# Kernel tuning notes

Measured on AMD Instinct MI355X. Metric: run time of the kernel, lower is better.

## Reference

```python
import math
import jax, jax.numpy as jnp
from jax import lax
import numpy as np

D_MODEL = 4096
BATCH = 8
SEQ = 2048
DEPTH = 2
DEC_BATCH = 4
DEC_SEQ = 4096

MIX_WIDTH = D_MODEL
GROUP_WIDTH = MIX_WIDTH // 4
HEAD_DIM = 128
DA_HEADS = GROUP_WIDTH // HEAD_DIM
DA_PATTERNS = ((128, 1), (512, 4), (2048, 16))
DA_QBLK = 64
ROPE_THETA = 500000.0
ROPE_DIMS = HEAD_DIM // 4
GQA_HEADS = GROUP_WIDTH // HEAD_DIM
GQA_KV_HEADS = GQA_HEADS // 4
GQA_QBLK = 128
AXIAL_THETA = 10000.0
GRID_W = 64
HY_CH = GROUP_WIDTH
HY_ORDER = 2
HY_SHORT = 3
HY_EMB = 33
HY_BANDS = (HY_EMB - 1) // 2
HY_FILTER_W = 64
HY_MIN_DECAY = 3.07
HY_MAX_DECAY = 15.35
ML_HEADS = 4
ML_HEAD_DIM = GROUP_WIDTH // ML_HEADS
ML_CHUNK = 64
FF_DIM = -(-8 * D_MODEL // (3 * 256)) * 256
EPS = 1e-6
IN_SPLIT_SIZES = (GROUP_WIDTH, GROUP_WIDTH, GROUP_WIDTH,
                  GQA_HEADS * HEAD_DIM, GQA_KV_HEADS * HEAD_DIM, GQA_KV_HEADS * HEAD_DIM,
                  (HY_ORDER + 1) * HY_CH,
                  GROUP_WIDTH, GROUP_WIDTH, GROUP_WIDTH, GROUP_WIDTH, 4 * ML_HEADS)
N_IN = sum(IN_SPLIT_SIZES)


F32 = jnp.float32


def rmsnorm(x, g):
    xf = x.astype(F32)
    y = xf * lax.rsqrt(jnp.mean(xf * xf, axis=-1, keepdims=True) + EPS)
    return (y * g.astype(F32)).astype(x.dtype)


def rope_tables(pos, dims, theta):
    inv = jnp.float32(theta) ** (-jnp.arange(0, dims, 2, dtype=F32) / dims)
    ang = pos[:, None] * inv[None, :]
    return jnp.cos(ang), jnp.sin(ang)


def apply_rope(x, cos, sin):
    xf = x.astype(F32)
    x1, x2 = jnp.split(xf, 2, axis=-1)
    c = cos[:, None, :]
    s = sin[:, None, :]
    return jnp.concatenate([x1 * c - x2 * s, x2 * c + x1 * s], axis=-1).astype(x.dtype)


def partial_rope(x, cos, sin):
    return jnp.concatenate([apply_rope(x[..., :ROPE_DIMS], cos, sin), x[..., ROPE_DIMS:]], axis=-1)


def axial_rope(x, cos_r, sin_r, cos_c, sin_c):
    half = HEAD_DIM // 2
    return jnp.concatenate([apply_rope(x[..., :half], cos_r, sin_r),
                            apply_rope(x[..., half:], cos_c, sin_c)], axis=-1)


def dilated_window_attention(q, k, v):
    B, L, H, Dh = q.shape
    nblk = L // DA_QBLK
    scale = Dh ** -0.5
    q_blocks = jnp.moveaxis(q.reshape(B, nblk, DA_QBLK, H, Dh), 1, 0)

    def one_block(args):
        qb, bi = args
        tq = bi * DA_QBLK + jnp.arange(DA_QBLK)
        ms, dens, nums = [], [], []
        for window, dil in DA_PATTERNS:
            half = window // dil // 2
            offs = jnp.arange(-half, half + 1) * dil
            idx = tq[:, None] + offs[None, :]
            valid = (idx >= 0) & (idx < L)
            idx = jnp.clip(idx, 0, L - 1)
            kg = k[:, idx]
            vg = v[:, idx]
            s = jnp.einsum('bqhd,bqkhd->bhqk', qb, kg, preferred_element_type=F32) * scale
            s = jnp.where(valid[None, None], s, -jnp.inf)
            m = jnp.max(s, axis=-1)
            p = jnp.exp(s - m[..., None])
            ms.append(m)
            dens.append(jnp.sum(p, axis=-1))
            nums.append(jnp.einsum('bhqk,bqkhd->bhqd', p.astype(v.dtype), vg,
                                   preferred_element_type=F32))
        m_all = jnp.stack(ms)
        w = jnp.exp(m_all - jnp.max(m_all, axis=0))
        den = jnp.sum(w * jnp.stack(dens), axis=0)
        num = jnp.sum(w[..., None] * jnp.stack(nums), axis=0)
        return (num / den[..., None]).astype(q.dtype)

    out = lax.map(one_block, (q_blocks, jnp.arange(nblk)))
    return out.transpose(1, 0, 3, 2, 4).reshape(B, L, H * Dh)


def gqa_attention(q, k, v):
    B, L, Hq, Dh = q.shape
    Hkv = k.shape[2]
    G = Hq // Hkv
    nblk = L // GQA_QBLK
    scale = Dh ** -0.5
    q_blocks = jnp.moveaxis(q.reshape(B, nblk, GQA_QBLK, Hkv, G, Dh), 1, 0)

    def one_block(qb):
        s = jnp.einsum('bqhgd,bkhd->bhgqk', qb, k, preferred_element_type=F32) * scale
        p = jax.nn.softmax(s, axis=-1)
        return jnp.einsum('bhgqk,bkhd->bqhgd', p.astype(v.dtype), v).astype(q.dtype)

    out = lax.map(one_block, q_blocks)
    return jnp.moveaxis(out, 0, 1).reshape(B, L, Hq * Dh)


def short_conv(u, w, b):
    pad = HY_SHORT // 2
    L = u.shape[1]
    up = jnp.pad(u, ((0, 0), (pad, pad), (0, 0)))
    y = b
    for j in range(HY_SHORT):
        y = y + up[:, j:j + L] * w[j]
    return y


def hyena_filters(L, w1, b1, fr1, w2, b2, fr2, w3, decay):
    n = jnp.arange(L, dtype=F32)
    t = n / (L - 1)
    f = jnp.linspace(1e-4, HY_BANDS - 1, HY_BANDS, dtype=F32)
    ang = (2.0 * math.pi / L) * n[:, None] * f[None, :]
    z = jnp.concatenate([t[:, None], jnp.cos(ang), -jnp.sin(ang)], axis=-1)
    h = jnp.sin(fr1.astype(F32) * (z @ w1.astype(F32) + b1.astype(F32)))
    h = jnp.sin(fr2.astype(F32) * (h @ w2.astype(F32) + b2.astype(F32)))
    h = h @ w3.astype(F32)
    r = jnp.abs(n - L // 2) / (L // 2)
    h = h * jnp.exp(-r[:, None] * decay.astype(F32)[None, :])
    return h.reshape(L, HY_ORDER, HY_CH)


def centred_fftconv(u, h):
    L = u.shape[1]
    U = jnp.fft.rfft(u, n=2 * L, axis=1)
    Hf = jnp.fft.rfft(h, n=2 * L, axis=0)
    y = jnp.fft.irfft(U * Hf[None], n=2 * L, axis=1)
    return y[:, L // 2:L // 2 + L]


def hyena_mixer(u, conv_w, conv_b, w1, b1, fr1, w2, b2, fr2, w3, decay, skip):
    L = u.shape[1]
    uc = short_conv(u, conv_w, conv_b).astype(F32)
    v, x1, x2 = jnp.split(uc, 3, axis=-1)
    h = hyena_filters(L, w1, b1, fr1, w2, b2, fr2, w3, decay)
    sk = skip.astype(F32).reshape(HY_ORDER, HY_CH)
    z = v
    for o, gate in enumerate((x1, x2)):
        z = gate * (centred_fftconv(z, h[:, o]) + sk[o] * z)
    return z.astype(u.dtype)


def mlstm_chunkwise(q, k, v, log_i, log_f):
    B, H, L, d = q.shape
    nc = L // ML_CHUNK

    def chunks(a):
        return jnp.moveaxis(a.reshape((B, H, nc, ML_CHUNK) + a.shape[3:]), 2, 0)

    causal = jnp.tril(jnp.ones((ML_CHUNK, ML_CHUNK), dtype=bool))

    def step(carry, xs):
        C, n, m = carry
        qc, kc, vc, li, lf = xs
        b = jnp.cumsum(lf, axis=-1)
        Dm = b[..., :, None] - b[..., None, :] + li[..., None, :]
        Dm = jnp.where(causal, Dm, -jnp.inf)
        inter = b + m[..., None]
        m_t = jnp.maximum(inter, jnp.max(Dm, axis=-1))
        Wm = jnp.exp(Dm - m_t[..., None])
        a_inter = jnp.exp(inter - m_t)
        S = jnp.einsum('bhtd,bhsd->bhts', qc, kc) * Wm
        num = a_inter[..., None] * jnp.einsum('bhtd,bhde->bhte', qc, C) + jnp.einsum('bhts,bhse->bhte', S, vc)
        den = a_inter * jnp.einsum('bhtd,bhd->bht', qc, n) + jnp.sum(S, axis=-1)
        h = num / jnp.maximum(jnp.abs(den), jnp.exp(-m_t))[..., None]
        bL = b[..., -1]
        g = bL[..., None] - b + li
        m_new = jnp.maximum(bL + m, jnp.max(g, axis=-1))
        a_old = jnp.exp(bL + m - m_new)
        wk = jnp.exp(g - m_new[..., None])
        C_new = a_old[..., None, None] * C + jnp.einsum('bhsd,bhse->bhde', kc * wk[..., None], vc)
        n_new = a_old[..., None] * n + jnp.einsum('bhs,bhsd->bhd', wk, kc)
        return (C_new, n_new, m_new), h

    init = (jnp.zeros((B, H, d, d), F32), jnp.zeros((B, H, d), F32), jnp.zeros((B, H), F32))
    _, hs = lax.scan(step, init, (chunks(q), chunks(k), chunks(v), chunks(log_i), chunks(log_f)))
    return jnp.moveaxis(hs, 0, 2).reshape(B, H, L, d)


def mlstm_mixer(q, k, v, o, gates, gate_b, norm_g):
    B, L, _ = q.shape

    def heads(a):
        return a.reshape(B, L, ML_HEADS, ML_HEAD_DIM).transpose(0, 2, 1, 3).astype(F32)

    qh = heads(q)
    kh = heads(k) * (ML_HEAD_DIM ** -0.5)
    vh = heads(v)
    g = (gates.astype(F32).reshape(B, L, 4, ML_HEADS) + gate_b.astype(F32)).transpose(2, 0, 3, 1)
    h_fwd = mlstm_chunkwise(qh, kh, vh, g[0], jax.nn.log_sigmoid(g[1]))
    fl = lambda a: jnp.flip(a, axis=2)
    h_bwd = fl(mlstm_chunkwise(fl(qh), fl(kh), fl(vh), fl(g[2]), fl(jax.nn.log_sigmoid(g[3]))))
    hs = h_fwd + h_bwd
    hs = hs * lax.rsqrt(jnp.mean(hs * hs, axis=-1, keepdims=True) + EPS)
    hs = hs.transpose(0, 2, 1, 3).reshape(B, L, GROUP_WIDTH) * norm_g.astype(F32)
    return (hs * jax.nn.sigmoid(o.astype(F32))).astype(q.dtype)


def trunk(x, norm1_g, w_in, qk_norm_g, hy_conv_w, hy_conv_b, hy_w1, hy_b1, hy_freq1,
          hy_w2, hy_b2, hy_freq2, hy_w3, hy_decay, hy_skip, ml_gate_b, ml_norm_g,
          w_out, norm2_g, w_gate, w_up, w_down, final_g):
    B, L, _ = x.shape
    rows = L // GRID_W
    cos_t, sin_t = rope_tables(jnp.arange(L, dtype=F32), ROPE_DIMS, ROPE_THETA)
    row_pos = jnp.repeat(jnp.arange(rows, dtype=F32), GRID_W)
    col_pos = jnp.tile(jnp.arange(GRID_W, dtype=F32), rows)
    cos_r, sin_r = rope_tables(row_pos, HEAD_DIM // 2, AXIAL_THETA)
    cos_c, sin_c = rope_tables(col_pos, HEAD_DIM // 2, AXIAL_THETA)
    bounds = np.cumsum(IN_SPLIT_SIZES)[:-1].tolist()
    for l in range(DEPTH):
        h = rmsnorm(x, norm1_g[l])
        proj = h @ w_in[l]
        (a_q, a_k, a_v, b_q, b_k, b_v, c_u, d_q, d_k, d_v, d_o, d_g) = jnp.split(proj, bounds, axis=-1)
        a_q = partial_rope(a_q.reshape(B, L, DA_HEADS, HEAD_DIM), cos_t, sin_t)
        a_k = partial_rope(a_k.reshape(B, L, DA_HEADS, HEAD_DIM), cos_t, sin_t)
        y_a = dilated_window_attention(a_q, a_k, a_v.reshape(B, L, DA_HEADS, HEAD_DIM))
        b_q = axial_rope(rmsnorm(b_q.reshape(B, L, GQA_HEADS, HEAD_DIM), qk_norm_g[l, 0]), cos_r, sin_r, cos_c, sin_c)
# ... rest of the reference not shown
```

## Files before the change

### kernel.hip

```cpp
#include <hip/hip_runtime.h>
#include <cstdio>
#include <cstdint>
#include <cmath>
namespace pg8 {
#define PG8_LAS __attribute__((address_space(3)))
typedef unsigned short bf16_t;
typedef short bf16x8 __attribute__((ext_vector_type(8)));
typedef float f32x4 __attribute__((ext_vector_type(4)));
typedef unsigned u32x4 __attribute__((ext_vector_type(4)));
constexpr int BM = 256, BK = 64, HALF = 128, HTB = HALF * BK * 2  , STAGE_BYTES = 8 * HTB, NXCD = 8, WGM = 8;

__host__ __device__ __forceinline__ int lds_byte(int r, int c) { const int st = (r >> 4) * 2 + (c >> 5), rr = r & 15, cc = c & 31, ob = rr * 64 + cc * 2; return st * 1024 + (ob ^ (((ob >> 9) & 1) << 5)); }
__host__ __device__ __forceinline__ void stage_rc(int b, int& R, int& C) { const int st = b / 1024, sb = b % 1024, swz = sb ^ (((sb >> 9) & 1) << 5); R = (st >> 1) * 16 + swz / 64; C = (st & 1) * 32 + (swz % 64) / 2; }
__host__ __device__ __forceinline__ int perm32(int rho) { const int n = rho >> 4, i = rho & 15; return 8 * (i >> 2) + 4 * n + (i & 3); }

struct Unit { int pm, pn; };
struct Gemm { const bf16_t* A; const bf16_t* Bt; int M, N, K; };

struct StaticOrder {
    int nM, nN, nwg, G, c;
    __host__ __device__ void init(int M, int N, int G_, int c_) { nM = M / BM; nN = N / BM; nwg = nM * nN; G = G_; c = c_; }
    __host__ __device__ bool next(int i, Unit& u) const {
        const long L = (long)i * G + c; if (L >= nwg) return false;
        int wgid = (int)L; { const int q = nwg / NXCD, r = nwg % NXCD, xcd = wgid % NXCD, off = wgid / NXCD; wgid = (xcd < r ? xcd * (q + 1) : r * (q + 1) + (xcd - r) * q) + off; }
// ... 453 lines not shown
    const float r = 1.0f / sqrtf(ss * (1.0f / DM) + EPS);
#pragma nounroll
    for (int j0 = 0; j0 < 16; j0 += 4) { f32x4 v[4];
#pragma unroll
        for (int j = 0; j < 4; ++j) v[j] = __builtin_nontemporal_load((const f32x4*)xr + lane + 64 * (j0 + j));
#pragma unroll
        for (int j = 0; j < 4; ++j) { const f32x4 gv = ((const f32x4*)g)[lane + 64 * (j0 + j)]; const f32x4 o = v[j] * r * gv;
            if constexpr (TO_BF16) { v2u w; w.x = pk2(o.x, o.y); w.y = pk2(o.z, o.w); ((v2u*)drow)[lane + 64 * (j0 + j)] = w; }
            else ((f32x4*)drow)[lane + 64 * (j0 + j)] = o; } }
}
template <bool TO_BF16>
__device__ __forceinline__ void rms_row2(const float* xa, const float* xb, const float* g, void* da, void* db, int lane) {
    f32x4 va[16], vb[16]; float sa = 0.f, sb = 0.f;
#pragma unroll
    for (int j = 0; j < 16; ++j) va[j] = __builtin_nontemporal_load((const f32x4*)xa + lane + 64 * j);
#pragma unroll
    for (int j = 0; j < 16; ++j) vb[j] = __builtin_nontemporal_load((const f32x4*)xb + lane + 64 * j);
#pragma unroll
    for (int j = 0; j < 16; ++j) sa += (va[j].x * va[j].x + va[j].y * va[j].y) + (va[j].z * va[j].z + va[j].w * va[j].w);
#pragma unroll
    for (int j = 0; j < 16; ++j) sb += (vb[j].x * vb[j].x + vb[j].y * vb[j].y) + (vb[j].z * vb[j].z + vb[j].w * vb[j].w);
    sa = wave_sum(sa); sb = wave_sum(sb);
    const float ra = 1.0f / sqrtf(sa * (1.0f / DM) + EPS), rb = 1.0f / sqrtf(sb * (1.0f / DM) + EPS);
#pragma unroll
    for (int j = 0; j < 16; ++j) { const f32x4 gv = ((const f32x4*)g)[lane + 64 * j]; const f32x4 oa = va[j] * ra * gv, ob = vb[j] * rb * gv;
        if constexpr (TO_BF16) { v2u w; w.x = pk2(oa.x, oa.y); w.y = pk2(oa.z, oa.w); ((v2u*)da)[lane + 64 * j] = w; v2u u; u.x = pk2(ob.x, ob.y); u.y = pk2(ob.z, ob.w); ((v2u*)db)[lane + 64 * j] = u; }
        else { ((f32x4*)da)[lane + 64 * j] = oa; ((f32x4*)db)[lane + 64 * j] = ob; } }
}
template <bool TO_BF16>
__device__ __forceinline__ void phase_rmsnorm_half(const Ctx& C, const float* src, const float* g, void* dst, int nrows = TOK_P) {
    for (int row = C.gw; row < nrows; row += C.NGW) { void* drow; if constexpr (TO_BF16) drow = (bf16*)dst + (size_t)row * DM; else drow = (float*)dst + (size_t)row * DM; rms_row<TO_BF16>(src + (size_t)row * DM, g, drow, C.lane); }
}
template <bool TO_BF16, int RPS>
struct SlotNormOrder : pg8::StaticOrder {
    const float* src; const float* g; void* dst; int nrows, gw, ngw, lane; mutable int k;
    __device__ __forceinline__ void* drow_of(int row) const { if constexpr (TO_BF16) return (bf16*)dst + (size_t)row * DM; else return (float*)dst + (size_t)row * DM; }
    __device__ __forceinline__ void slot() const {
#pragma nounroll
        for (int q = 0; q < RPS; q += 2) { const int row = gw + ngw * (k * RPS + q), row2 = row + ngw; if (row >= nrows) break;
            int ln = lane; asm volatile("" : "+v"(ln));
            if (RPS > 1 && q + 1 < RPS && row2 < nrows) rms_row2<TO_BF16>(src + (size_t)row * DM, src + (size_t)row2 * DM, g, drow_of(row), drow_of(row2), ln);
            else rms_row<TO_BF16>(src + (size_t)row * DM, g, drow_of(row), ln); }
        ++k;
    }
    __device__ __forceinline__ void done(const pg8::Unit&) const { slot(); }
    __device__ __forceinline__ void flush() const { while (gw + ngw * (k * RPS) < nrows) slot(); }
};
__device__ __forceinline__ void phase_prep(const Ctx& C, int l) {
    bf16* proj = (bf16*)(C.ws + WS_PROJ);
    const float* cosA = (const float*)(C.ws + WS_ROPE); const float* sinA = cosA + 4096 * 16; const float* cosX = sinA + 4096 * 16; const float* sinX = cosX + 64 * 32;
    const float* qkg = C.a->in[I_QKG] + l * 256;
    {
        const int d1 = C.lane < 32 ? C.lane : C.lane + 32, d2 = d1 + 32; const float gq1 = qkg[d1], gq2 = qkg[d2], gk1 = qkg[128 + d1], gk2 = qkg[128 + d2];
        for (int row0 = C.gw; row0 < NTOK; row0 += 2 * C.NGW) {
            float a1[2][4], a2[2][4], ca[2][4], sa[2][4], b1[2][10], b2[2][10], cc[2], sn[2];
#pragma unroll
            for (int u = 0; u < 2; ++u) { const int row = row0 + u * C.NGW; if (row < NTOK) {
                const int t = seq_pos(row); const bf16* pr = proj + (size_t)row * NPROJ;
#pragma unroll
                for (int k = 0; k < 4; ++k) { const int idx = 64 * k + C.lane, hh = idx >> 4, i = idx & 15; const int col = (hh < 8 ? C_AQ + hh * 128 : C_AK + (hh - 8) * 128) + i;
                    a1[u][k] = bf2f(pr[col]); a2[u][k] = bf2f(pr[col + 16]); ca[u][k] = cosA[t * 16 + i]; sa[u][k] = sinA[t * 16 + i]; }
#pragma unroll
                for (int hh = 0; hh < 10; ++hh) { const int base = hh < 8 ? C_BQ + hh * 128 : C_BK + (hh - 8) * 128; b1[u][hh] = bf2f(pr[base + d1]); b2[u][hh] = bf2f(pr[base + d2]); }
                cc[u] = C.lane < 32 ? cosX[(t >> 6) * 32 + C.lane] : cosX[(t & 63) * 32 + C.lane - 32];
                sn[u] = C.lane < 32 ? sinX[(t >> 6) * 32 + C.lane] : sinX[(t & 63) * 32 + C.lane - 32]; } }
#pragma unroll
            for (int u = 0; u < 2; ++u) { const int row = row0 + u * C.NGW; if (row < NTOK) {
                bf16* pr = proj + (size_t)row * NPROJ; const float c = cc[u], s = sn[u];
#pragma unroll
                for (int k = 0; k < 4; ++k) { const int idx = 64 * k + C.lane, hh = idx >> 4, i = idx & 15; const int col = (hh < 8 ? C_AQ + hh * 128 : C_AK + (hh - 8) * 128) + i;
                    pr[col] = (bf16)f2bf(a1[u][k] * ca[u][k] - a2[u][k] * sa[u][k]); pr[col + 16] = (bf16)f2bf(a2[u][k] * ca[u][k] + a1[u][k] * sa[u][k]); }
#pragma unroll
                for (int hh = 0; hh < 10; ++hh) { const int base = hh < 8 ? C_BQ + hh * 128 : C_BK + (hh - 8) * 128;
                    const float ss = wave_sum(b1[u][hh] * b1[u][hh] + b2[u][hh] * b2[u][hh]); const float r = 1.0f / sqrtf(ss * (1.0f / 128.0f) + EPS);
                    const float x1 = b1[u][hh] * r * (hh < 8 ? gq1 : gk1), x2 = b2[u][hh] * r * (hh < 8 ? gq2 : gk2);
                    pr[base + d1] = (bf16)f2bf(x1 * c - x2 * s); pr[base + d2] = (bf16)f2bf(x2 * c + x1 * s); } } }
        }
    }
    {
        LAS float* tile = (LAS float*)C.lds + C.wave * (64 * 65);
        const float* cw = C.a->in[I_HCW] + l * 3 * 3072; const float* cb = C.a->in[I_HCB] + l * 3072; bf16* uct = (bf16*)(C.ws + WS_UCT);
        for (int it = C.gw; it < (NTOK / 64) * 48; it += C.NGW) {
            const int tb = it / 48, cbk = it % 48, cg = cbk * 64 + C.lane; const int row0 = tb * 64, t0 = seq_pos(row0), L = row0 < TOK_P ? L_P : L_S;
            const float w0 = cw[cg], w1 = cw[3072 + cg], w2 = cw[2 * 3072 + cg], bb = cb[cg];
            const bf16* p = proj + (size_t)row0 * NPROJ + C_CU + cg;
            unsigned short u[66];
#pragma unroll
            for (int j = 0; j < 64; ++j) u[j + 1] = p[(size_t)j * NPROJ];
            u[0] = t0 > 0 ? p[-(ptrdiff_t)NPROJ] : (unsigned short)0; u[65] = t0 + 64 < L ? p[(size_t)64 * NPROJ] : (unsigned short)0;
#pragma unroll
            for (int j = 0; j < 64; ++j) tile[C.lane * 65 + j] = bb + bf2f(u[j]) * w0 + bf2f(u[j + 1]) * w1 + bf2f(u[j + 2]) * w2;
            LDS_WAIT(); asm volatile("" ::: "memory");
#pragma unroll
            for (int k = 0; k < 8; ++k) { const int id = C.lane + 64 * k, ch = id >> 3, part = id & 7; const LAS float* s = tile + ch * 65 + part * 8;
                v4u o; o.x = pk2(s[0], s[1]); o.y = pk2(s[2], s[3]); o.z = pk2(s[4], s[5]); o.w = pk2(s[6], s[7]);
                *(v4u*)(uct + (size_t)(cbk * 64 + ch) * NTOK + row0 + part * 8) = o; }
            LDS_WAIT(); asm volatile("" ::: "memory");
        }
        __syncthreads();
    }
    {
        const float* gates = (const float*)(C.ws + WS_GATES); const float* gb = C.a->in[I_MLGB] + l * 16; float* gc = (float*)(C.ws + WS_GCUM);
        LAS float* tot = (LAS float*)C.lds;
        for (int it = C.bid; it < 12 * 4 * 2; it += C.G) {
            const int dir = it & 1, h = (it >> 1) & 3, sq = it >> 3; const int L = sq < B_P ? L_P : L_S; const int row0 = sq < B_P ? sq * L_P : TOK_P + (sq - B_P) * L_S;
            const float bi = gb[(2 * dir) * 4 + h], bf_ = gb[(2 * dir + 1) * 4 + h]; const int nch = L / 512;
            float xs[8], gis[8]; float carry = 0.f;
            __syncthreads();
#pragma unroll
            for (int c = 0; c < 8; ++c) if (c < nch) {
                const int sidx = (C.wave * nch + c) * 64 + C.lane; const int tl = dir == 0 ? sidx : L - 1 - sidx; const int row = row0 + tl;
                gis[c] = gates[(size_t)row * 16 + (2 * dir) * 4 + h] + bi; const float gf = gates[(size_t)row * 16 + (2 * dir + 1) * 4 + h] + bf_;
                float x = fminf(gf, 0.f) - log1pf(__expf(-fabsf(gf)));
#pragma unroll
                for (int o = 1; o < 64; o <<= 1) { const float y = __shfl_up(x, o); if (C.lane >= o) x += y; }
                x += carry; carry = __shfl(x, 63); xs[c] = x;
            }
            if (C.lane == 0) tot[C.wave] = carry;
            __syncthreads();
            float pre = 0.f;
            for (int w = 0; w < C.wave; ++w) pre += tot[w];
#pragma unroll
            for (int c = 0; c < 8; ++c) if (c < nch) {
                const int sidx = (C.wave * nch + c) * 64 + C.lane; const int tl = dir == 0 ? sidx : L - 1 - sidx; const int row = row0 + tl;
                gc[(size_t)((2 * dir) * 4 + h) * NTOK + row] = xs[c] + pre; gc[(size_t)((2 * dir + 1) * 4 + h) * NTOK + row] = gis[c];
            }
        }
        __syncthreads();
    }
// ... 174 lines not shown
  for (int j = 0; j < NT; ++j) {
    if (MODE == 1 && tid < 64 && j + 1 < NT) cst = gkc[(j + 1) * KVBLK + tid] - gkl[(j + 1) * KVBLK + tid];
    const bool more = j + 2 < NT;
    if (NVB == 3) { if (more) { STAGE_V(); STAGE_K(); } }
    else { if (j + 1 < NT) STAGE_V(); if (more) STAGE_K(); }
    SBAR(); qkt_dk<DK>(p0, p1, K_lds + kc * SHM_KD, qr, r32, hi);
    if (MODE == 1) {
      const int b = j & 1;
      const int dbase = dbase0 + 64 * j;
      const int wmin = dk0 + 64 * j - wid * QBLK - 31, wmax = dk0 + 64 * j + 63 - wid * QBLK;
      const bool need_mask = dir == 0 ? (wmax > 0) : (wmin < 0);
      const float* cs = cs_l + b * 64 + 4 * hi;
#pragma unroll
      for (int g = 0; g < 4; ++g) { const f32x4 c0 = *(const f32x4*)(cs + 8 * g), c1 = *(const f32x4*)(cs + 32 + 8 * g);
#pragma unroll
        for (int i = 0; i < 4; ++i) { const int r = 4 * g + i;
          p0[r] *= __builtin_amdgcn_exp2f((gql - c0[i]) * 1.4426950408889634f - 4.0f); p1[r] *= __builtin_amdgcn_exp2f((gql - c1[i]) * 1.4426950408889634f - 4.0f); } }
      if (need_mask) {
#pragma unroll
        for (int r = 0; r < 16; ++r) { const int d0_ = dbase + (r & 3) + 8 * (r >> 2) + 4 * hi, d1_ = d0_ + 32;
          const bool ok0 = dir == 0 ? (d0_ <= 0) : (d0_ >= 0), ok1 = dir == 0 ? (d1_ <= 0) : (d1_ >= 0);
          p0[r] = ok0 ? p0[r] : 0.f; p1[r] = ok1 ? p1[r] : 0.f; }
      }
      l_reg += pack_p(p0, p1, pa0, pa1, pa2, pa3);
    } else {
      if (MODE == 2) {
        const int wmin = dk0 + 64 * j - wid * QBLK - 31, wmax = dk0 + 64 * j + 63 - wid * QBLK;
        if ((wmin > 256 && wmax <= 1024) || (wmax < -256 && wmin >= -1024)) {
#pragma unroll
          for (int r = 0; r < 16; ++r) { const float b = b16[(r & 3) + 4 * ((r >> 2) & 1)]; p0[r] += b; p1[r] += b; }
        } else dil_bias(p0, p1, dbase0 + 64 * j, hi);
      }
      float mn, alpha; partialSM(p0, p1, m_reg, mn, alpha);
      if (__any(alpha < 1.f)) { if (hi == 0) al_l[r32] = alpha; asm volatile("s_waitcnt lgkmcnt(0)" ::: "memory");
        for (int d = 0; d < 4; ++d) for (int r = 0; r < 16; ++r) o[d][r] *= al_l[crow(r, hi)]; }
      finishSM(p0, p1, alpha, l_reg, pa0, pa1, pa2, pa3);
    }
    SBAR();
    pv_d0(o, vb0 + vcur * (int)SHM_V, pa0, pa1, pa2, pa3);
    kc = kc == 2 ? 0 : kc + 1; vcur = vcur == NVB - 1 ? 0 : vcur + 1;
    if (MODE == 1) { if (more) { if (KP == 2) asm volatile("s_waitcnt vmcnt(2)" ::: "memory"); else asm volatile("s_waitcnt vmcnt(4)" ::: "memory"); } else asm volatile("s_waitcnt vmcnt(0)" ::: "memory");
      if (tid < 64 && j + 1 < NT) cs_l[((j + 1) & 1) * 64 + tid] = cst; }
    if (more) { if (NVB == 3) { if (KP == 2) WAITBAR(4); else WAITBAR(6); } else { if (KP == 2) WAITBAR(2); else WAITBAR(4); } }
    else WAITBAR(0);
  }
  if (hi == 0) li_l[r32] = l_reg; asm volatile("s_waitcnt lgkmcnt(0)" ::: "memory");
  float rli[16];
#pragma unroll
  for (int r = 0; r < 16; ++r) { const float lv = li_l[crow(r, hi)]; rli[r] = (MODE == 1) ? 1.0f / fmaxf(fabsf(lv), 1.0f) : __builtin_amdgcn_rcpf(lv); }
  store_o_tile(o, rli, Ob + (long)(wid * QBLK) * LDO, LDO, ldsl, wid, lane);
  __syncthreads();
#undef STAGE_K
#undef STAGE_V
}
template <int MODE, int LDQ, int LDK, int LDV>
__device__ __forceinline__ void flash_body2(const unsigned short* __restrict__ Qb, const unsigned short* __restrict__ Kh, const unsigned short* __restrict__ Vh, int NT, int dk0,
                                            unsigned short* Ob, int LDO, __attribute__((address_space(3))) unsigned char* ldsl, int tid) {
  typedef __attribute__((address_space(3))) unsigned LU;
  constexpr int DK = 128, SHM_KD = KVBLK * DK * 2, CPR = DK / 8;
  char* lds = (char*)ldsl;
  const int wid = __builtin_amdgcn_readfirstlane(tid >> 6), lane = tid & 63, r32 = lane & 31, hi = lane >> 5;
  char* K_lds = lds + 3 * SHM_V;
  float* ws = (float*)(lds + 3 * SHM_V + 3 * SHM_KD) + wid * 64; float* li_l = ws; float* al_l = ws + 32;
  float m_reg = -1e30f, l_reg = 0; f32x16 o[4] = {}; bf16x8 qr[8];
  const unsigned short* Qw = Qb + (long)(wid * QBLK + r32) * LDQ + hi * 8;
#pragma unroll
  for (int d0 = 0; d0 < 8; ++d0) qr[d0] = *reinterpret_cast<const bf16x8*>(Qw + d0 * 16);
  const int vb0 = (int)(uintptr_t)ldsl + v_rd_base(lane);
  const int dbase0 = dk0 - (wid * QBLK + r32);
  const int krow = tid / CPR, kch = (tid % CPR) ^ (krow & 7);
  const unsigned voffk = (unsigned)(krow * LDK) * 2u + (unsigned)kch * 16u;
  const int vkk = (tid >> 7) * 8 + ((tid >> 2) & 7), vk = (vkk & ~0xC) | ((vkk & 4) << 1) | ((vkk & 8) >> 1), vc = ((tid >> 5) & 3) * 32 + (tid & 3) * 8;
  const unsigned voffv = (unsigned)(vk * LDV + vc) * 2u;
  const char* kp = (const char*)Kh; const char* vp = (const char*)Vh; int ks = 0, vs = 0;
  LU* const kl0 = (LU*)(ldsl + 3 * SHM_V + wid * 1024); LU* const vl0 = (LU*)(ldsl + wid * 1024);
#define STAGE_K() do { _Pragma("unroll") for (int i_ = 0; i_ < 2; ++i_) __builtin_amdgcn_global_load_lds((const unsigned*)(kp + voffk + (unsigned)(i_ * 32) * (LDK * 2u)), kl0 + (ks * SHM_KD + i_ * 8192) / 4, 16, 0, 0); \
    kp += KVBLK * LDK * 2; ks = ks == 2 ? 0 : ks + 1; } while (0)
#define STAGE_V() do { _Pragma("unroll") for (int i_ = 0; i_ < 2; ++i_) __builtin_amdgcn_global_load_lds((const unsigned*)(vp + voffv + (unsigned)(i_ * 32) * (LDV * 2u)), vl0 + (vs * SHM_V + i_ * 8192) / 4, 16, 0, 0); \
    vp += KVBLK * LDV * 2; vs = vs == 2 ? 0 : vs + 1; } while (0)
#define RESC(a) do { if (__any((a) < 1.f)) { if (hi == 0) al_l[r32] = (a); asm volatile("s_waitcnt lgkmcnt(0)" ::: "memory"); \
    for (int d = 0; d < 4; ++d) for (int r = 0; r < 16; ++r) o[d][r] *= al_l[crow(r, hi)]; } } while (0)
#define BIAS(P0, P1, t) do { if (MODE == 2) dil_bias(P0, P1, dbase0 + 64 * (t), hi); } while (0)
  f32x16 pA0, pA1, pB0, pB1; float mnA, mnB, alA, alB; bf16x8 pa0, pa1, pa2, pa3;
  STAGE_K(); STAGE_V(); STAGE_K(); STAGE_K(); STAGE_V();
  WAITBAR(4);
  qkt_dk<DK>(pA0, pA1, K_lds, qr, r32, hi); BIAS(pA0, pA1, 0); partialSM(pA0, pA1, m_reg, mnA, alA);
  asm volatile("s_waitcnt lgkmcnt(0)" ::: "memory"); __builtin_amdgcn_s_barrier(); asm volatile("" ::: "memory");
  int kn = 1, vcur = 0;
  for (int j = 0; j < NT; j += 2) {
    const bool m3 = j + 3 < NT, m2 = j + 2 < NT;
    if (m3) STAGE_K(); if (m2) STAGE_V();
    SBAR(); qkt_dk<DK>(pB0, pB1, K_lds + kn * SHM_KD, qr, r32, hi); kn = kn == 2 ? 0 : kn + 1;
    finishSM(pA0, pA1, alA, l_reg, pa0, pa1, pa2, pa3); SBAR();
    pv_d0(o, vb0 + vcur * (int)SHM_V, pa0, pa1, pa2, pa3); vcur = vcur == 2 ? 0 : vcur + 1;
    BIAS(pB0, pB1, j + 1); partialSM(pB0, pB1, m_reg, mnB, alB); RESC(alB);
    if (m3) WAITBAR(4); else if (m2) WAITBAR(2); else WAITBAR(0);
    const bool n3 = j + 4 < NT, n2 = j + 3 < NT;
    if (n3) STAGE_K(); if (n2) STAGE_V();
    SBAR(); if (m2) { qkt_dk<DK>(pA0, pA1, K_lds + kn * SHM_KD, qr, r32, hi); kn = kn == 2 ? 0 : kn + 1; }
    finishSM(pB0, pB1, alB, l_reg, pa0, pa1, pa2, pa3); SBAR();
    pv_d0(o, vb0 + vcur * (int)SHM_V, pa0, pa1, pa2, pa3); vcur = vcur == 2 ? 0 : vcur + 1;
    if (m2) { BIAS(pA0, pA1, j + 2); partialSM(pA0, pA1, m_reg, mnA, alA); RESC(alA); }
    if (n3) WAITBAR(4); else if (n2) WAITBAR(2); else WAITBAR(0);
  }
  if (hi == 0) li_l[r32] = l_reg; asm volatile("s_waitcnt lgkmcnt(0)" ::: "memory");
  float rli[16];
// ... 271 lines not shown
    __syncthreads();
    for (int t = C.tid; t < L; t += NTHR) su[t] = bf2f(vch[t]);
    for (int o = 0; o < 2; ++o) {
        const float* h = hf + (size_t)(o * 1024 + c) * L; const float sk = skip[o * 1024 + c];
        for (int i = C.tid; i < 2 * L; i += NTHR) { const int n = i - L / 2; sh[i] = (n >= 0 && n < L) ? h[n] : 0.f; }
        __syncthreads();
        const LAS float* in = o == 0 ? su : sz;
        if (C.tid < L / 8) {
            const int t0 = 8 * C.tid; float acc[8];
#pragma unroll
            for (int j = 0; j < 8; ++j) acc[j] = 0.f;
            for (int s8 = 0; s8 < L; s8 += 8) {
                const f32x4 ua = *(const LAS f32x4*)(in + s8), ub = *(const LAS f32x4*)(in + s8 + 4); const float uu[8] = {ua.x, ua.y, ua.z, ua.w, ub.x, ub.y, ub.z, ub.w};
                const LAS f32x4* hp = (const LAS f32x4*)(sh + (t0 - s8 + L - 8)); const f32x4 h0 = hp[0], h1 = hp[1], h2 = hp[2], h3 = hp[3];
                const float hh[16] = {h0.x, h0.y, h0.z, h0.w, h1.x, h1.y, h1.z, h1.w, h2.x, h2.y, h2.z, h2.w, h3.x, h3.y, h3.z, h3.w};
#pragma unroll
                for (int j = 0; j < 8; ++j)
#pragma unroll
                    for (int jj = 0; jj < 8; ++jj) acc[j] += uu[jj] * hh[8 + j - jj];
            }
            if (o == 0) {
#pragma unroll
                for (int j = 0; j < 8; ++j) { const int t = t0 + j; sz[t] = bf2f(x1ch[t]) * (acc[j] + sk * su[t]); }
            } else {
#pragma unroll
                for (int j = 0; j < 8; ++j) { const int t = t0 + j; y[(size_t)(row0 + t) * DM + 2048 + c] = (bf16)f2bf(bf2f(x2ch[t]) * (acc[j] + sk * sz[t])); }
            }
        }
        __syncthreads();
    }
}
__device__ __forceinline__ void c_transpose_chunk(const Ctx& C, int k) {
    LAS unsigned short* tile = (LAS unsigned short*)C.lds + C.wave * (64 * 72);
    const bf16* uct = (const bf16*)(C.ws + WS_UCT) + (size_t)1024 * NTOK; bf16* yy = (bf16*)(C.ws + WS_HA);
    { const int it = C.gw + k * C.NGW; if (it >= (NTOK / 64) * 16) return;
        const int tb = it >> 4, cbk = it & 15;
#pragma unroll
        for (int k = 0; k < 8; ++k) { const int id = C.lane + 64 * k, chw = id >> 3, part = id & 7; const v4u w = *(const v4u*)(uct + (size_t)(cbk * 64 + chw) * NTOK + tb * 64 + part * 8);
            *(LAS v4u*)(tile + chw * 72 + part * 8) = w; }
        LDS_WAIT(); asm volatile("" ::: "memory");
#pragma unroll
        for (int k = 0; k < 8; ++k) { const int id = C.lane + 64 * k, tok = id >> 3, cp = id & 7; unsigned short e[8];
#pragma unroll
            for (int j = 0; j < 8; ++j) e[j] = tile[(cp * 8 + j) * 72 + tok];
            v4u w; w.x = e[0] | ((unsigned)e[1] << 16); w.y = e[2] | ((unsigned)e[3] << 16); w.z = e[4] | ((unsigned)e[5] << 16); w.w = e[6] | ((unsigned)e[7] << 16);
            *(v4u*)(yy + (size_t)(tb * 64 + tok) * DM + 2048 + cbk * 64 + cp * 8) = w; }
        LDS_WAIT(); asm volatile("" ::: "memory");
    }
}
__device__ __forceinline__ void post_head(const Ctx& C, int l, int rb, int h) {
    const bf16* proj = (const bf16*)(C.ws + WS_PROJ); bf16* y = (bf16*)(C.ws + WS_HA); const bf16* dh = (const bf16*)(C.ws + WS_DH);
    const int col = h * 256 + 4 * C.lane; const f32x4 gv = *(const f32x4*)(C.a->in[I_MLNG] + l * 1024 + col);
#pragma nounroll
    for (int i = 0; i < 32; i += 8) {
        v2u a[8], b[8], o[8];
#pragma unroll
        for (int u = 0; u < 8; ++u) { const size_t row = (size_t)(rb + C.wave + 8 * (i + u));
            a[u] = *(const v2u*)(dh + row * 1024 + col); b[u] = *(const v2u*)(dh + (size_t)NTOK * 1024 + row * 1024 + col); o[u] = *(const v2u*)(proj + row * NPROJ + C_DO + col); }
#pragma unroll
        for (int u = 0; u < 8; ++u) { const size_t row = (size_t)(rb + C.wave + 8 * (i + u));
            const float h0 = bflo(a[u].x) + bflo(b[u].x), h1 = bfhi(a[u].x) + bfhi(b[u].x), h2 = bflo(a[u].y) + bflo(b[u].y), h3 = bfhi(a[u].y) + bfhi(b[u].y);
            const float ss = wave_sum((h0 * h0 + h1 * h1) + (h2 * h2 + h3 * h3));
            const float r = 1.0f / sqrtf(ss * (1.0f / 256.0f) + EPS);
            const float y0 = h0 * r * gv.x / (1.0f + __expf(-bflo(o[u].x))), y1 = h1 * r * gv.y / (1.0f + __expf(-bfhi(o[u].x))), y2 = h2 * r * gv.z / (1.0f + __expf(-bflo(o[u].y))), y3 = h3 * r * gv.w / (1.0f + __expf(-bfhi(o[u].y)));
            v2u w; w.x = pk2(y0, y1); w.y = pk2(y2, y3); *(v2u*)(y + row * DM + 3072 + col) = w; }
    }
}
__device__ __forceinline__ void phase_mix_d(const Ctx& C, int l) {
    const bf16* proj = (const bf16*)(C.ws + WS_PROJ); const float* gc = (const float*)(C.ws + WS_GCUM); bf16* dh = (bf16*)(C.ws + WS_DH);
    const bf16* cst = (const bf16*)(C.ws + WS_CST); const float* nstb = (const float*)(C.ws + WS_NST);
    LAS unsigned char* ldsg = C.lds;
    const int vcu = (C.G & 7) == 0 ? (C.bid & 7) * (C.G >> 3) + (C.bid >> 3) : C.bid;
    const int NI = ((NTOK / 64) * 16 + C.NGW - 1) / C.NGW; int kt = 0;
    for (int it2 = vcu; it2 < 512; it2 += C.G) {
        int sq, h, qb;
        { const int it = 2 * it2; if (it < 512) { sq = B_P + (it >> 7); h = (it >> 5) & 3; qb = (it >> 1) & 15; } else { const int r = it - 512; sq = r >> 6; h = (r >> 4) & 3; qb = (r >> 1) & 7; } }
        const int L = sq < B_P ? L_P : L_S, row0 = sq < B_P ? sq * L_P : TOK_P + (sq - B_P) * L_S, nc = L / 256; const bf16* base = proj + (size_t)row0 * NPROJ; const int q0 = qb * 256;
        for (int eh = 0; eh < 2; ++eh) {
            const bf16* Qb = base + (size_t)q0 * NPROJ + C_DQ + h * 256; const bf16* Kb = base + (size_t)q0 * NPROJ + C_DK + h * 256; const bf16* Vb = base + (size_t)q0 * NPROJ + C_DV + h * 256 + eh * 128;
            bf16* of = dh + (size_t)(row0 + q0) * 1024 + h * 256 + eh * 128;
            for (int dir = 0; dir < 2; ++dir) {
                const float* gcs = gc + (size_t)((2 * dir) * 4 + h) * NTOK + row0; const float* gls = gc + (size_t)((2 * dir + 1) * 4 + h) * NTOK + row0;
                const bool inter = dir == 0 ? (qb > 0) : (qb < nc - 1); const float gref = inter ? (dir == 0 ? gcs[q0 - 1] : gcs[q0 + 256]) : 0.f;
                const int st = ml_state_index(sq, h, dir, qb);
                att::flash_body<1, 256, NPROJ, NPROJ, NPROJ>(Qb, Kb, Vb, 4, 0, gcs + q0, gcs + q0, gls + q0, dir, inter ? cst + (size_t)st * 65536 + (size_t)(eh * 128) * 256 : nullptr, nstb + (size_t)st * 256, gref,
                                                             of + (size_t)dir * NTOK * 1024, 1024, ldsg, opaque_tid());
            }
            if (kt < NI) { const Ctx C2 = make_ctx(C.lds); c_transpose_chunk(C2, kt); ++kt; __syncthreads(); }
        }
        { const Ctx C2 = make_ctx(C.lds); post_head(C2, l, row0 + q0, h); }
    }
    for (; kt < NI; ++kt) { const Ctx C2 = make_ctx(C.lds); c_transpose_chunk(C2, kt); }
}
__device__ __forceinline__ void unit_decode(int u, int& sq, int& h, int& qb) { if (u < 512) { const int r = u; sq = B_P + (r >> 7); h = (r >> 4) & 7; qb = r & 15; } else { const int r = u - 512; sq = r >> 6; h = (r >> 3) & 7; qb = r & 7; } }
__device__ __forceinline__ void phase_mix_b(const Ctx& C, int l) {
    const bf16* proj = (const bf16*)(C.ws + WS_PROJ); bf16* y = (bf16*)(C.ws + WS_HA); LAS unsigned char* ldsg = C.lds;
    const int vcu = (C.G & 7) == 0 ? (C.bid & 7) * (C.G >> 3) + (C.bid >> 3) : C.bid;
    for (int it = vcu; it < 1024; it += C.G) {
        int sq, h, qb; unit_decode(it, sq, h, qb);
        const int L = sq < B_P ? L_P : L_S, row0 = sq < B_P ? sq * L_P : TOK_P + (sq - B_P) * L_S; const bf16* base = proj + (size_t)row0 * NPROJ; const int q0 = qb * 256;
        att::flash_body2<0, NPROJ, NPROJ, NPROJ>(base + (size_t)q0 * NPROJ + C_BQ + h * 128, base + C_BK + (h >> 2) * 128, base + C_BV + (h >> 2) * 128, L / 64, 0, y + (size_t)(row0 + q0) * DM + 1024 + h * 128, DM, ldsg, C.tid);
    }
}
__device__ __forceinline__ void phase_mix_a(const Ctx& C, int l) {
    const bf16* proj = (const bf16*)(C.ws + WS_PROJ); bf16* y = (bf16*)(C.ws + WS_HA); LAS unsigned char* ldsg = C.lds;
    const int vcu = (C.G & 7) == 0 ? (C.bid & 7) * (C.G >> 3) + (C.bid >> 3) : C.bid;
    for (int it = vcu; it < 1024; it += C.G) {
        int sq, h, qb; unit_decode(it, sq, h, qb);
        const int L = sq < B_P ? L_P : L_S, row0 = sq < B_P ? sq * L_P : TOK_P + (sq - B_P) * L_S; const bf16* base = proj + (size_t)row0 * NPROJ; const int q0 = qb * 256;
        const int klo = q0 - 1024 < 0 ? 0 : q0 - 1024, khi = q0 + 256 + 1024 > L ? L : q0 + 256 + 1024;
        att::flash_body<2, 128, NPROJ, NPROJ, NPROJ>(base + (size_t)q0 * NPROJ + C_AQ + h * 128, base + (size_t)klo * NPROJ + C_AK + h * 128, base + (size_t)klo * NPROJ + C_AV + h * 128, (khi - klo) / 64, klo - q0, nullptr, nullptr, nullptr, 0,
                                                     nullptr, nullptr, 0.f, y + (size_t)(row0 + q0) * DM + h * 128, DM, ldsg, C.tid);
    }
}
__device__ __forceinline__ void phase_mix_c(const Ctx& C, int l) {
    unsigned* ctr = (unsigned*)(C.ws + WS_CTL) + CW_QUEUE + 64 * l; volatile LAS unsigned* slot = (volatile LAS unsigned*)(C.lds + LDSCTL_OFF + 64);
    for (;;) {
        __syncthreads();
        if (C.tid == 0) *slot = __hip_atomic_fetch_add(ctr, 1u, __ATOMIC_RELAXED, __HIP_MEMORY_SCOPE_AGENT);
        __syncthreads();
        const int it = (int)*slot;
        constexpr int NS_REST = (CV_ALL - CV_IN) / 64, NS_IN = CV_IN / 64;
        const int NC = NS_REST + (l == 0 ? NS_IN : 0), NT = 2048 + NC;
        if (it >= NT) break;
        const int cb = (it * NC) / NT, ca = ((it + 1) * NC) / NT, fi = it - cb;
        if (ca == cb) { const Ctx C2 = make_ctx(C.lds); hy::hyena_fft_unit(C2, l, fi & 1023, fi < 1024 ? 1 : 0); }
        else if (cb < NS_REST) { const Ctx C2 = make_ctx(C.lds); convert_super_item(C2, l, CV_IN + 64 * cb); }
        else { const Ctx C2 = make_ctx(C.lds); convert_super_item(C2, 1, 64 * (cb - NS_REST)); }
    }
    __syncthreads();
}
constexpr int NPH = 9, NPHASES = 2 * NPH + 1;
constexpr int R3 = 24576, R1 = NTOK - R3;
#define IN(k) ph_in(k)
#define SEAM(k) do { if (IN(k) && IN((k) + 1)) { XcdBarrier b_; b_.bar = (unsigned*)(ldargs()->ws + WS_CTL) + CW_BAR; b_.x = xb_xcc_id(); b_.st = MISC + 8; xcd_barrier(b_); } } while (0)
template <int l> __device__ __forceinline__ void layer_body(LAS unsigned char* lds, volatile LAS unsigned* MISC) {
        const int pb = l * NPH;
        if (IN(pb + 0)) {
            const Ctx C = make_ctx(lds); CArgs& args = *C.a; bf16* hA = (bf16*)(C.ws + WS_HA); float* out = args.out;
            if (l == 0) phase_convert_weights(C, 0, 0, CV_IN);
            if (l == 0) phase_rope_tables(C);
            phase_hyena_filters(C, l);
            if (l == 0) phase_rmsnorm_half<true>(C, args.in[I_XP], args.in[I_N1G], hA);
            (void)out;
        }
        SEAM(pb + 0);
        if (IN(pb + 1)) {
            const Ctx C = make_ctx(lds);
            {
                CArgs& args = *C.a; const float* nsrc = l == 0 ? args.in[I_XS] : args.out + (size_t)R3 * DM;
                pg8::Gemm g{(const bf16*)(C.ws + WS_HA), (const bf16*)(C.ws + WS_WIN), TOK_P, NPROJ, DM};
                SlotNormOrder<true, 2> S; S.init(TOK_P, NPROJ, C.G, C.bid); S.src = nsrc; S.g = args.in[I_N1G] + l * DM; S.dst = (bf16*)(C.ws + WS_HA) + (size_t)(l == 0 ? TOK_P : R3) * DM; S.nrows = l == 0 ? TOK_P : R1; S.gw = C.gw; S.ngw = C.NGW; S.lane = C.lane; S.k = 0;
                pg8::EpiProj E{(bf16*)(C.ws + WS_PROJ), NPROJ, (float*)(C.ws + WS_GATES), C_DG / 256};
                pg8::gemm_phase<pg8::EpiProj, SlotNormOrder<true, 2>, PG8_ALIGN, PG8_SP2>(lds, g, S, E);
                S.flush();
            }
            { XcdBarrier b_; b_.bar = (unsigned*)(ldargs()->ws + WS_CTL) + CW_BAR; b_.x = xb_xcc_id(); b_.st = MISC + 8; xcd_barrier(b_); }
            {   const Ctx C1 = make_ctx(lds); const size_t r0 = (size_t)TOK_P;
                pg8::Gemm g{(const bf16*)(C1.ws + WS_HA) + r0 * DM, (const bf16*)(C1.ws + WS_WIN), TOK_P, NPROJ, DM}; pg8::StaticOrder S; S.init(TOK_P, NPROJ, C1.G, C1.bid);
                pg8::EpiProj E{(bf16*)(C1.ws + WS_PROJ) + r0 * NPROJ, NPROJ, (float*)(C1.ws + WS_GATES) + r0 * 16, C_DG / 256};
                pg8::gemm_phase<pg8::EpiProj, pg8::StaticOrder, PG8_ALIGN, PG8_SP2>(lds, g, S, E);
            }
        }
        SEAM(pb + 1);
        if (IN(pb + 2)) { const Ctx C = make_ctx(lds); phase_prep(C, l); }
// ... 95 lines not shown
```

Measured before the change: 24.79 ms.

## Add ping-pong flash attention body with 4-deep K/V staging for mixers A and B

Adds a new flash attention routine that software-pipelines two score tiles (QK^T of the next tile overlapping softmax and PV of the current one), with four-slot K/V LDS rings, lazy rescaling of the output accumulator, and a fast bias path for the dilated sliding-window mask. Both the dilated-window mixer and the GQA mixer now call it in place of their older bodies. The RoPE/qk-norm prep loop also drops from two rows per iteration to one, and the mLSTM post-head loop is cut from 8 to 4 rows per batch, presumably to cut register pressure. The aim is to hide LDS and softmax latency behind matrix-core work, at the cost of more LDS usage and more complex control flow.

```diff
diff --git a/kernel.hip b/kernel.hip
--- a/kernel.hip
+++ b/kernel.hip
@@ -529,29 +529,24 @@
     const float* qkg = C.a->in[I_QKG] + l * 256;
     {
         const int d1 = C.lane < 32 ? C.lane : C.lane + 32, d2 = d1 + 32; const float gq1 = qkg[d1], gq2 = qkg[d2], gk1 = qkg[128 + d1], gk2 = qkg[128 + d2];
-        for (int row0 = C.gw; row0 < NTOK; row0 += 2 * C.NGW) {
-            float a1[2][4], a2[2][4], ca[2][4], sa[2][4], b1[2][10], b2[2][10], cc[2], sn[2];
-#pragma unroll
-            for (int u = 0; u < 2; ++u) { const int row = row0 + u * C.NGW; if (row < NTOK) {
-                const int t = seq_pos(row); const bf16* pr = proj + (size_t)row * NPROJ;
-#pragma unroll
-                for (int k = 0; k < 4; ++k) { const int idx = 64 * k + C.lane, hh = idx >> 4, i = idx & 15; const int col = (hh < 8 ? C_AQ + hh * 128 : C_AK + (hh - 8) * 128) + i;
-                    a1[u][k] = bf2f(pr[col]); a2[u][k] = bf2f(pr[col + 16]); ca[u][k] = cosA[t * 16 + i]; sa[u][k] = sinA[t * 16 + i]; }
-#pragma unroll
-                for (int hh = 0; hh < 10; ++hh) { const int base = hh < 8 ? C_BQ + hh * 128 : C_BK + (hh - 8) * 128; b1[u][hh] = bf2f(pr[base + d1]); b2[u][hh] = bf2f(pr[base + d2]); }
-                cc[u] = C.lane < 32 ? cosX[(t >> 6) * 32 + C.lane] : cosX[(t & 63) * 32 + C.lane - 32];
-                sn[u] = C.lane < 32 ? sinX[(t >> 6) * 32 + C.lane] : sinX[(t & 63) * 32 + C.lane - 32]; } }
-#pragma unroll
-            for (int u = 0; u < 2; ++u) { const int row = row0 + u * C.NGW; if (row < NTOK) {
-                bf16* pr = proj + (size_t)row * NPROJ; const float c = cc[u], s = sn[u];
-#pragma unroll
-                for (int k = 0; k < 4; ++k) { const int idx = 64 * k + C.lane, hh = idx >> 4, i = idx & 15; const int col = (hh < 8 ? C_AQ + hh * 128 : C_AK + (hh - 8) * 128) + i;
-                    pr[col] = (bf16)f2bf(a1[u][k] * ca[u][k] - a2[u][k] * sa[u][k]); pr[col + 16] = (bf16)f2bf(a2[u][k] * ca[u][k] + a1[u][k] * sa[u][k]); }
-#pragma unroll
-                for (int hh = 0; hh < 10; ++hh) { const int base = hh < 8 ? C_BQ + hh * 128 : C_BK + (hh - 8) * 128;
-                    const float ss = wave_sum(b1[u][hh] * b1[u][hh] + b2[u][hh] * b2[u][hh]); const float r = 1.0f / sqrtf(ss * (1.0f / 128.0f) + EPS);
-                    const float x1 = b1[u][hh] * r * (hh < 8 ? gq1 : gk1), x2 = b2[u][hh] * r * (hh < 8 ? gq2 : gk2);
-                    pr[base + d1] = (bf16)f2bf(x1 * c - x2 * s); pr[base + d2] = (bf16)f2bf(x2 * c + x1 * s); } } }
+        for (int row = C.gw; row < NTOK; row += C.NGW) {
+            const int t = seq_pos(row); bf16* pr = proj + (size_t)row * NPROJ;
+            float a1[4], a2[4], ca[4], sa[4], b1[10], b2[10];
+#pragma unroll
+            for (int k = 0; k < 4; ++k) { const int idx = 64 * k + C.lane, hh = idx >> 4, i = idx & 15; const int col = (hh < 8 ? C_AQ + hh * 128 : C_AK + (hh - 8) * 128) + i;
+                a1[k] = bf2f(pr[col]); a2[k] = bf2f(pr[col + 16]); ca[k] = cosA[t * 16 + i]; sa[k] = sinA[t * 16 + i]; }
+#pragma unroll
+            for (int hh = 0; hh < 10; ++hh) { const int base = hh < 8 ? C_BQ + hh * 128 : C_BK + (hh - 8) * 128; b1[hh] = bf2f(pr[base + d1]); b2[hh] = bf2f(pr[base + d2]); }
+            const float c = C.lane < 32 ? cosX[(t >> 6) * 32 + C.lane] : cosX[(t & 63) * 32 + C.lane - 32];
+            const float s = C.lane < 32 ? sinX[(t >> 6) * 32 + C.lane] : sinX[(t & 63) * 32 + C.lane - 32];
+#pragma unroll
+            for (int k = 0; k < 4; ++k) { const int idx = 64 * k + C.lane, hh = idx >> 4, i = idx & 15; const int col = (hh < 8 ? C_AQ + hh * 128 : C_AK + (hh - 8) * 128) + i;
+                pr[col] = (bf16)f2bf(a1[k] * ca[k] - a2[k] * sa[k]); pr[col + 16] = (bf16)f2bf(a2[k] * ca[k] + a1[k] * sa[k]); }
+#pragma unroll
+            for (int hh = 0; hh < 10; ++hh) { const int base = hh < 8 ? C_BQ + hh * 128 : C_BK + (hh - 8) * 128;
+                const float ss = wave_sum(b1[hh] * b1[hh] + b2[hh] * b2[hh]); const float r = 1.0f / sqrtf(ss * (1.0f / 128.0f) + EPS);
+                const float x1 = b1[hh] * r * (hh < 8 ? gq1 : gk1), x2 = b2[hh] * r * (hh < 8 ? gq2 : gk2);
+                pr[base + d1] = (bf16)f2bf(x1 * c - x2 * s); pr[base + d2] = (bf16)f2bf(x2 * c + x1 * s); }
         }
     }
     {
@@ -832,6 +827,69 @@
   __syncthreads();
 #undef STAGE_K
 #undef STAGE_V
+}
+template <int MODE, int LDQ, int LDK, int LDV>
+__device__ __forceinline__ void flash_body3(const unsigned short* __restrict__ Qb, const unsigned short* __restrict__ Kh, const unsigned short* __restrict__ Vh, int NT, int dk0,
+                                            unsigned short* Ob, int LDO, __attribute__((address_space(3))) unsigned char* ldsl, int tid) {
+  typedef __attribute__((address_space(3))) unsigned LU;
+  constexpr int DK = 128, SHM_KD = KVBLK * DK * 2, CPR = DK / 8;
+  char* lds = (char*)ldsl;
+  const int wid = __builtin_amdgcn_readfirstlane(tid >> 6), lane = tid & 63, r32 = lane & 31, hi = lane >> 5;
+  char* K_lds = lds + 4 * SHM_V;
+  float* ws = (float*)(lds + 4 * SHM_V + 4 * SHM_KD) + wid * 64; float* li_l = ws; float* al_l = ws + 32;
+  float m_reg = -1e30f, l_reg = 0; f32x16 o[4] = {}; bf16x8 qr[8];
+  const unsigned short* Qw = Qb + (long)(wid * QBLK + r32) * LDQ + hi * 8;
+#pragma unroll
+  for (int d0 = 0; d0 < 8; ++d0) qr[d0] = *reinterpret_cast<const bf16x8*>(Qw + d0 * 16);
+  const int vb0 = (int)(uintptr_t)ldsl + v_rd_base(lane);
+  const int dbase0 = dk0 - (wid * QBLK + r32);
+  const int krow = tid / CPR, kch = (tid % CPR) ^ (krow & 7);
+  const unsigned voffk = (unsigned)(krow * LDK) * 2u + (unsigned)kch * 16u;
+  const int vkk = (tid >> 7) * 8 + ((tid >> 2) & 7), vk = (vkk & ~0xC) | ((vkk & 4) << 1) | ((vkk & 8) >> 1), vc = ((tid >> 5) & 3) * 32 + (tid & 3) * 8;
+  const unsigned voffv = (unsigned)(vk * LDV + vc) * 2u;
+  float b16[8];
+#pragma unroll
+  for (int i = 0; i < 8; ++i) b16[i] = (MODE == 2 && ((dbase0 + 4 * hi + (i & 3) + 8 * (i >> 2)) & 15) == 0) ? 0.f : -__builtin_inff();
+  const char* kp = (const char*)Kh; const char* vp = (const char*)Vh; int ks = 0, vs = 0;
+  LU* const kl0 = (LU*)(ldsl + 4 * SHM_V + wid * 1024); LU* const vl0 = (LU*)(ldsl + wid * 1024);
+#define STAGE_K() do { _Pragma("unroll") for (int i_ = 0; i_ < 2; ++i_) __builtin_amdgcn_global_load_lds((const unsigned*)(kp + voffk + (unsigned)(i_ * 32) * (LDK * 2u)), kl0 + (ks * SHM_KD + i_ * 8192) / 4, 16, 0, 0); \
+    kp += KVBLK * LDK * 2; ks = (ks + 1) & 3; } while (0)
+#define STAGE_V() do { _Pragma("unroll") for (int i_ = 0; i_ < 2; ++i_) __builtin_amdgcn_global_load_lds((const unsigned*)(vp + voffv + (unsigned)(i_ * 32) * (LDV * 2u)), vl0 + (vs * SHM_V + i_ * 8192) / 4, 16, 0, 0); \
+    vp += KVBLK * LDV * 2; vs = (vs + 1) & 3; } while (0)
+#define RESC(a) do { if (__any((a) < 1.f)) { if (hi == 0) al_l[r32] = (a); asm volatile("s_waitcnt lgkmcnt(0)" ::: "memory"); \
+    for (int d = 0; d < 4; ++d) for (int r = 0; r < 16; ++r) o[d][r] *= al_l[crow(r, hi)]; } } while (0)
+#define BIAS(P0, P1, t) do { if (MODE == 2) { const int wmin_ = dk0 + 64 * (t) - wid * QBLK - 31, wmax_ = dk0 + 64 * (t) + 63 - wid * QBLK; \
+    if ((wmin_ > 256 && wmax_ <= 1024) || (wmax_ < -256 && wmin_ >= -1024)) { _Pragma("unroll") for (int r_ = 0; r_ < 16; ++r_) { const float b_ = b16[(r_ & 3) + 4 * ((r_ >> 2) & 1)]; P0[r_] += b_; P1[r_] += b_; } } \
+    else dil_bias(P0, P1, dbase0 + 64 * (t), hi); } } while (0)
+  f32x16 pA0, pA1, pB0, pB1; float mnA, mnB, alA, alB; bf16x8 pa0, pa1, pa2, pa3;
+  STAGE_K(); STAGE_K(); STAGE_K(); STAGE_V(); STAGE_V();
+  WAITBAR(0);
+  qkt_dk<DK>(pA0, pA1, K_lds, qr, r32, hi); BIAS(pA0, pA1, 0); partialSM(pA0, pA1, m_reg, mnA, alA);
+  asm volatile("s_waitcnt lgkmcnt(0)" ::: "memory"); __builtin_amdgcn_s_barrier(); asm volatile("" ::: "memory");
+  int kn = 1, vcur = 0;
+  for (int j = 0; j < NT; j += 2) {
+    if (j + 3 < NT) STAGE_K(); if (j + 4 < NT) STAGE_K(); if (j + 2 < NT) STAGE_V(); if (j + 3 < NT) STAGE_V();
+    SBAR(); qkt_dk<DK>(pB0, pB1, K_lds + kn * SHM_KD, qr, r32, hi); kn = (kn + 1) & 3;
+    finishSM(pA0, pA1, alA, l_reg, pa0, pa1, pa2, pa3); SBAR();
+    pv_d0(o, vb0 + vcur * (int)SHM_V, pa0, pa1, pa2, pa3); vcur = (vcur + 1) & 3;
+    BIAS(pB0, pB1, j + 1); partialSM(pB0, pB1, m_reg, mnB, alB); RESC(alB);
+    const bool m2 = j + 2 < NT;
+    SBAR(); if (m2) { qkt_dk<DK>(pA0, pA1, K_lds + kn * SHM_KD, qr, r32, hi); kn = (kn + 1) & 3; }
+    finishSM(pB0, pB1, alB, l_reg, pa0, pa1, pa2, pa3); SBAR();
+    pv_d0(o, vb0 + vcur * (int)SHM_V, pa0, pa1, pa2, pa3); vcur = (vcur + 1) & 3;
+    if (m2) { BIAS(pA0, pA1, j + 2); partialSM(pA0, pA1, m_reg, mnA, alA); RESC(alA); }
+    WAITBAR(0);
+  }
+  if (hi == 0) li_l[r32] = l_reg; asm volatile("s_waitcnt lgkmcnt(0)" ::: "memory");
+  float rli[16];
+#pragma unroll
+  for (int r = 0; r < 16; ++r) rli[r] = __builtin_amdgcn_rcpf(li_l[crow(r, hi)]);
+  store_o_tile(o, rli, Ob + (long)(wid * QBLK) * LDO, LDO, ldsl, wid, lane);
+  __syncthreads();
+#undef STAGE_K
+#undef STAGE_V
+#undef RESC
+#undef BIAS
 }
 template <int MODE, int LDQ, int LDK, int LDV>
 __device__ __forceinline__ void flash_body2(const unsigned short* __restrict__ Qb, const unsigned short* __restrict__ Kh, const unsigned short* __restrict__ Vh, int NT, int dk0,
@@ -1209,13 +1267,13 @@
     const bf16* proj = (const bf16*)(C.ws + WS_PROJ); bf16* y = (bf16*)(C.ws + WS_HA); const bf16* dh = (const bf16*)(C.ws + WS_DH);
     const int col = h * 256 + 4 * C.lane; const f32x4 gv = *(const f32x4*)(C.a->in[I_MLNG] + l * 1024 + col);
 #pragma nounroll
-    for (int i = 0; i < 32; i += 8) {
-        v2u a[8], b[8], o[8];
-#pragma unroll
-        for (int u = 0; u < 8; ++u) { const size_t row = (size_t)(rb + C.wave + 8 * (i + u));
+    for (int i = 0; i < 32; i += 4) {
+        v2u a[4], b[4], o[4];
+#pragma unroll
+        for (int u = 0; u < 4; ++u) { const size_t row = (size_t)(rb + C.wave + 8 * (i + u));
             a[u] = *(const v2u*)(dh + row * 1024 + col); b[u] = *(const v2u*)(dh + (size_t)NTOK * 1024 + row * 1024 + col); o[u] = *(const v2u*)(proj + row * NPROJ + C_DO + col); }
 #pragma unroll
-        for (int u = 0; u < 8; ++u) { const size_t row = (size_t)(rb + C.wave + 8 * (i + u));
+        for (int u = 0; u < 4; ++u) { const size_t row = (size_t)(rb + C.wave + 8 * (i + u));
             const float h0 = bflo(a[u].x) + bflo(b[u].x), h1 = bfhi(a[u].x) + bfhi(b[u].x), h2 = bflo(a[u].y) + bflo(b[u].y), h3 = bfhi(a[u].y) + bfhi(b[u].y);
             const float ss = wave_sum((h0 * h0 + h1 * h1) + (h2 * h2 + h3 * h3));
             const float r = 1.0f / sqrtf(ss * (1.0f / 256.0f) + EPS);
@@ -1256,7 +1314,7 @@
     for (int it = vcu; it < 1024; it += C.G) {
         int sq, h, qb; unit_decode(it, sq, h, qb);
         const int L = sq < B_P ? L_P : L_S, row0 = sq < B_P ? sq * L_P : TOK_P + (sq - B_P) * L_S; const bf16* base = proj + (size_t)row0 * NPROJ; const int q0 = qb * 256;
-        att::flash_body2<0, NPROJ, NPROJ, NPROJ>(base + (size_t)q0 * NPROJ + C_BQ + h * 128, base + C_BK + (h >> 2) * 128, base + C_BV + (h >> 2) * 128, L / 64, 0, y + (size_t)(row0 + q0) * DM + 1024 + h * 128, DM, ldsg, C.tid);
+        att::flash_body3<0, NPROJ, NPROJ, NPROJ>(base + (size_t)q0 * NPROJ + C_BQ + h * 128, base + C_BK + (h >> 2) * 128, base + C_BV + (h >> 2) * 128, L / 64, 0, y + (size_t)(row0 + q0) * DM + 1024 + h * 128, DM, ldsg, C.tid);
     }
 }
 __device__ __forceinline__ void phase_mix_a(const Ctx& C, int l) {
@@ -1266,8 +1324,8 @@
         int sq, h, qb; unit_decode(it, sq, h, qb);
         const int L = sq < B_P ? L_P : L_S, row0 = sq < B_P ? sq * L_P : TOK_P + (sq - B_P) * L_S; const bf16* base = proj + (size_t)row0 * NPROJ; const int q0 = qb * 256;
         const int klo = q0 - 1024 < 0 ? 0 : q0 - 1024, khi = q0 + 256 + 1024 > L ? L : q0 + 256 + 1024;
-        att::flash_body<2, 128, NPROJ, NPROJ, NPROJ>(base + (size_t)q0 * NPROJ + C_AQ + h * 128, base + (size_t)klo * NPROJ + C_AK + h * 128, base + (size_t)klo * NPROJ + C_AV + h * 128, (khi - klo) / 64, klo - q0, nullptr, nullptr, nullptr, 0,
-                                                     nullptr, nullptr, 0.f, y + (size_t)(row0 + q0) * DM + h * 128, DM, ldsg, C.tid);
+        att::flash_body3<2, NPROJ, NPROJ, NPROJ>(base + (size_t)q0 * NPROJ + C_AQ + h * 128, base + (size_t)klo * NPROJ + C_AK + h * 128, base + (size_t)klo * NPROJ + C_AV + h * 128, (khi - klo) / 64, klo - q0,
+                                                     y + (size_t)(row0 + q0) * DM + h * 128, DM, ldsg, C.tid);
     }
 }
 __device__ __forceinline__ void phase_mix_c(const Ctx& C, int l) {
```

Result: no change. 24.77 ms, median of 2 (-0.1%).
